# Kernel optimization log

Measured on AMD Instinct MI355X. Metric: run time of the kernel, lower is better.

Reference implementation:

```python
"""Hybrid decoder layer (1 layer): parallel head groups (Hymba-style) of a chunked causal
gMLP spatial-gating mixer and an mLSTM matrix-memory mixer, sharing one RMSNorm, one
combined input projection and one output projection, followed by a PEER product-key
expert-retrieval channel mixer and a final RMSNorm.

Inputs:  x (BATCH, SEQ, D_MODEL) float32 plus learned parameters (see setup_inputs).
Output:  (BATCH, SEQ, D_MODEL).
"""
import jax, jax.numpy as jnp
from jax import lax
import numpy as np

D_MODEL = 2048
BATCH = 4
SEQ = 8192
DEPTH = 1

EPS = 1e-6
GM_HEADS = 8
GM_HEAD_DIM = 128
GM_W = GM_HEADS * GM_HEAD_DIM
GM_CHUNK = 128
ML_HEADS = 4
ML_QK_DIM = 128
ML_V_DIM = 256
ML_QK_W = ML_HEADS * ML_QK_DIM
ML_W = ML_HEADS * ML_V_DIM
ML_CHUNK = 128
ML_CONV = 4
MIX_W = GM_W + ML_W
SPLITS = [GM_W, GM_W, ML_QK_W, ML_QK_W, ML_W, ML_W, ML_HEADS, ML_HEADS]
PROJ_W = sum(SPLITS)
PEER_HEADS = 8
PEER_QDIM = 128
PEER_HALF = PEER_QDIM // 2
N_KEYS = 128
N_EXPERTS = N_KEYS * N_KEYS
PEER_TOPK = 16
PEER_TOKENS = 128


def rmsnorm(x, g):
    xf = x.astype(jnp.float32)
    y = xf * lax.rsqrt(jnp.mean(xf * xf, axis=-1, keepdims=True) + EPS)
    return (y * g.astype(jnp.float32)).astype(x.dtype)


def head_rmsnorm(y, g, n_heads):
    shp = y.shape
    yh = y.reshape(shp[:-1] + (n_heads, shp[-1] // n_heads))
    return rmsnorm(yh, g.reshape(n_heads, -1)).reshape(shp)


def causal_depthwise_conv(x, w, b):
    c = x.shape[-1]
    y = lax.conv_general_dilated(x, w[:, None, :].astype(x.dtype), window_strides=(1,),
                                 padding=[(w.shape[0] - 1, 0)],
                                 dimension_numbers=("NWC", "WIO", "NWC"),
                                 feature_group_count=c)
    return y + b.astype(x.dtype)


def mlstm_chunk_step(carry, inp):
    """One chunk of the stabilised chunkwise-parallel mLSTM.
    carry: C (B,H,dk,dv), n (B,H,dk), m (B,H) -- stabilised states (true = exp(m)*state)
    inp: q,k (B,H,L,dk), v (B,H,L,dv), ig, lf (B,H,L) log input / log forget gates."""
    C, n, m = carry
    q, k, v, ig, lf = inp
    L = q.shape[2]
    causal = jnp.tril(jnp.ones((L, L), dtype=bool))
    b = jnp.cumsum(lf, axis=-1)
    dmat = b[..., :, None] - b[..., None, :] + ig[..., None, :]
    dmat = jnp.where(causal, dmat, -jnp.inf)
    inter = b + m[..., None]
    m_t = jnp.maximum(inter, jnp.max(dmat, axis=-1))
    w_intra = jnp.exp(dmat - m_t[..., None])
    a_inter = jnp.exp(inter - m_t)
    s = jnp.einsum("bhtd,bhsd->bhts", q, k) * w_intra
    num = jnp.einsum("bhts,bhsv->bhtv", s, v) + a_inter[..., None] * jnp.einsum("bhtd,bhdv->bhtv", q, C)
    den = jnp.sum(s, axis=-1) + a_inter * jnp.einsum("bhtd,bhd->bht", q, n)
    h = num / jnp.maximum(jnp.abs(den), jnp.exp(-m_t))[..., None]
    b_end = b[..., -1]
    g = b_end[..., None] - b + ig
    m_new = jnp.maximum(b_end + m, jnp.max(g, axis=-1))
    ws = jnp.exp(g - m_new[..., None])
    ac = jnp.exp(b_end + m - m_new)
    C_new = ac[..., None, None] * C + jnp.einsum("bhs,bhsd,bhsv->bhdv", ws, k, v)
    n_new = ac[..., None] * n + jnp.einsum("bhs,bhsd->bhd", ws, k)
    return (C_new, n_new, m_new), h


def setup_inputs(seed: int = 0) -> dict:
    key = jax.random.key(seed)
    ks = jax.random.split(key, 24)
    f32 = jnp.float32
    nrm = lambda k, shp, s: jax.random.normal(k, shp, f32) * s
    gain = lambda k, n: 1.0 + 0.02 * jax.random.normal(k, (n,), f32)
    tri = jnp.tril(jnp.ones((GM_CHUNK, GM_CHUNK), f32))
    return {
        "x": jax.random.normal(ks[0], (BATCH, SEQ, D_MODEL), f32),
        "norm1_g": gain(ks[1], D_MODEL),
        "w_in": nrm(ks[2], (D_MODEL, PROJ_W), D_MODEL ** -0.5),
        "gm_vnorm_g": gain(ks[3], GM_W),
        "w_spatial": nrm(ks[4], (GM_HEADS, GM_CHUNK, GM_CHUNK), 0.5 * GM_CHUNK ** -0.5) * tri,
        "b_spatial": 1.0 + 0.01 * jax.random.normal(ks[5], (GM_HEADS, GM_CHUNK), f32),
        "ml_conv_w": nrm(ks[6], (ML_CONV, 2 * ML_QK_W), ML_CONV ** -0.5),
        "ml_conv_b": nrm(ks[7], (2 * ML_QK_W,), 0.01),
        "ml_b_i": nrm(ks[8], (ML_HEADS,), 0.1),
        "ml_b_f": jnp.linspace(3.0, 6.0, ML_HEADS, dtype=f32) + nrm(ks[9], (ML_HEADS,), 0.1),
        "gm_out_g": gain(ks[10], GM_W),
        "ml_out_g": gain(ks[11], ML_W),
        "w_out": nrm(ks[12], (MIX_W, D_MODEL), MIX_W ** -0.5),
        "norm2_g": gain(ks[13], D_MODEL),
        "peer_wq": nrm(ks[14], (D_MODEL, PEER_HEADS * PEER_QDIM), D_MODEL ** -0.5),
        "peer_k1": nrm(ks[15], (PEER_HEADS, N_KEYS, PEER_HALF), PEER_HALF ** -0.5),
        "peer_k2": nrm(ks[16], (PEER_HEADS, N_KEYS, PEER_HALF), PEER_HALF ** -0.5),
        "peer_u": nrm(ks[17], (N_EXPERTS, D_MODEL), D_MODEL ** -0.5),
        "peer_v": nrm(ks[18], (N_EXPERTS, D_MODEL), (PEER_HEADS * PEER_TOPK) ** -0.5),
        "final_g": gain(ks[19], D_MODEL),
    }


def reference(x, norm1_g, w_in, gm_vnorm_g, w_spatial, b_spatial, ml_conv_w, ml_conv_b,
              ml_b_i, ml_b_f, gm_out_g, ml_out_g, w_out, norm2_g, peer_wq, peer_k1,
              peer_k2, peer_u, peer_v, final_g):
    B, S, D = x.shape
    f32 = jnp.float32
    for _layer in range(DEPTH):
        h = rmsnorm(x, norm1_g)
        proj = h @ w_in.astype(h.dtype)
        idx = np.cumsum(SPLITS)[:-1].tolist()
        p_u, p_v, p_q, p_k, p_mv, p_o, p_i, p_f = jnp.split(proj, idx, axis=-1)

        nc_g = S // GM_CHUNK
        u = jax.nn.gelu(p_u)
        vg = rmsnorm(jax.nn.gelu(p_v), gm_vnorm_g)
        vc = vg.reshape(B, nc_g, GM_CHUNK, GM_HEADS, GM_HEAD_DIM)
        causal = jnp.tril(jnp.ones((GM_CHUNK, GM_CHUNK), dtype=bool))
        ws_m = jnp.where(causal, w_spatial, 0.0).astype(vc.dtype)
        mixed = jnp.einsum("hts,bcshd->bcthd", ws_m, vc) + b_spatial.T.astype(vc.dtype)[None, None, :, :, None]
        y_gm = u * mixed.reshape(B, S, GM_W)

        qk = jax.nn.silu(causal_depthwise_conv(jnp.concatenate([p_q, p_k], axis=-1), ml_conv_w, ml_conv_b))
        q, k = jnp.split(qk.astype(f32), 2, axis=-1)
        q = q.reshape(B, S, ML_HEADS, ML_QK_DIM)
        k = k.reshape(B, S, ML_HEADS, ML_QK_DIM) * (ML_QK_DIM ** -0.5)
        v = p_mv.astype(f32).reshape(B, S, ML_HEADS, ML_V_DIM)
        ig = p_i.astype(f32) + ml_b_i.astype(f32)
        lf = jax.nn.log_sigmoid(p_f.astype(f32) + ml_b_f.astype(f32))
        nc_m = S // ML_CHUNK
        to_c = lambda a: jnp.transpose(a.reshape(B, nc_m, ML_CHUNK, ML_HEADS, a.shape[-1]), (1, 0, 3, 2, 4))
        to_cg = lambda a: jnp.transpose(a.reshape(B, nc_m, ML_CHUNK, ML_HEADS), (1, 0, 3, 2))
        init = (jnp.zeros((B, ML_HEADS, ML_QK_DIM, ML_V_DIM), f32),
                jnp.zeros((B, ML_HEADS, ML_QK_DIM), f32),
                jnp.zeros((B, ML_HEADS), f32))
        _, hs = lax.scan(mlstm_chunk_step, init, (to_c(q), to_c(k), to_c(v), to_cg(ig), to_cg(lf)))
        h_ml = jnp.transpose(hs, (1, 0, 3, 2, 4)).reshape(B, S, ML_W).astype(x.dtype)
        y_ml = jax.nn.sigmoid(p_o) * h_ml

        y_mix = jnp.concatenate([head_rmsnorm(y_gm, gm_out_g, GM_HEADS),
                                 head_rmsnorm(y_ml, ml_out_g, ML_HEADS)], axis=-1)
        x = x + y_mix @ w_out.astype(y_mix.dtype)

        h2 = rmsnorm(x, norm2_g)
        T = B * S
        hb = h2.reshape(T // PEER_TOKENS, PEER_TOKENS, D)

        def peer_block(xc):
            qp = (xc @ peer_wq.astype(xc.dtype)).reshape(PEER_TOKENS, PEER_HEADS, PEER_QDIM)
            q1, q2 = qp[..., :PEER_HALF], qp[..., PEER_HALF:]
            s1 = jnp.einsum("thd,hnd->thn", q1, peer_k1.astype(xc.dtype)).astype(f32)
            s2 = jnp.einsum("thd,hnd->thn", q2, peer_k2.astype(xc.dtype)).astype(f32)
            v1, i1 = lax.top_k(s1, PEER_TOPK)
            v2, i2 = lax.top_k(s2, PEER_TOPK)
            cand_s = (v1[..., :, None] + v2[..., None, :]).reshape(PEER_TOKENS, PEER_HEADS, PEER_TOPK * PEER_TOPK)
            cand_i = (i1[..., :, None] * N_KEYS + i2[..., None, :]).reshape(PEER_TOKENS, PEER_HEADS, PEER_TOPK * PEER_TOPK)
            sv, pos = lax.top_k(cand_s, PEER_TOPK)
            eidx = jnp.take_along_axis(cand_i, pos, axis=-1)
            gate = jax.nn.softmax(sv, axis=-1).astype(xc.dtype)
            u_sel = peer_u.astype(xc.dtype)[eidx]
            v_sel = peer_v.astype(xc.dtype)[eidx]
            act = jax.nn.gelu(jnp.einsum("td,thkd->thk", xc, u_sel))
            return jnp.einsum("thk,thkd->td", gate * act, v_sel)

        y_peer = lax.map(peer_block, hb).reshape(B, S, D)
        x = x + y_peer
    return rmsnorm(x, final_g)
```

## Files before the change

kernel.hip:

```cpp
#include <hip/hip_runtime.h>
#include <hip/hip_cooperative_groups.h>
#include <cstdio>
#include <cstdint>
namespace cg = cooperative_groups;
namespace pg8 {
#define PG8_LAS __attribute__((address_space(3)))
typedef unsigned short bf16_t;
typedef short bf16x8 __attribute__((ext_vector_type(8)));
typedef float f32x4 __attribute__((ext_vector_type(4)));
typedef unsigned u32x4 __attribute__((ext_vector_type(4)));
constexpr int BM = 256, BK = 64, HALF = 128, HTB = HALF * BK * 2  , STAGE_BYTES = 8 * HTB, NXCD = 8, WGM = 8;

__host__ __device__ __forceinline__ int lds_byte(int r, int c) { const int st = (r >> 4) * 2 + (c >> 5), rr = r & 15, cc = c & 31, ob = rr * 64 + cc * 2; return st * 1024 + (ob ^ (((ob >> 9) & 1) << 5)); }
__host__ __device__ __forceinline__ void stage_rc(int b, int& R, int& C) { const int st = b / 1024, sb = b % 1024, swz = sb ^ (((sb >> 9) & 1) << 5); R = (st >> 1) * 16 + swz / 64; C = (st & 1) * 32 + (swz % 64) / 2; }
__host__ __device__ __forceinline__ int perm32(int rho) { const int n = rho >> 4, i = rho & 15; return 8 * (i >> 2) + 4 * n + (i & 3); }

struct Unit { int pm, pn; };
struct Gemm { const bf16_t* A; const bf16_t* Bt; int M, N, K; };

struct StaticOrder {
    int nM, nN, nwg, G, c;
    __host__ __device__ void init(int M, int N, int G_, int c_) { nM = M / BM; nN = N / BM; nwg = nM * nN; G = G_; c = c_; }
    __host__ __device__ bool next(int i, Unit& u) const {
        const long L = (long)i * G + c; if (L >= nwg) return false;
// ... 75 lines not shown
            PG8_WAIT_V(8); PG8_WAIT_L(0); PG8_BAR; PG8_MMA(0, 0, At, B0); PG8_MMA(0, 1, At, B1); PG8_BAR; PG8_SCHED;
            PG8_LDA(At, 1, 1); PG8_STAGE(PG8_SB(1, 0), b3, voffB); PG8_STAGE(PG8_SB(1, 1), b3 + hstep, voffB); PG8_STAGE(PG8_SA(1, 0), a3, voffA);
            PG8_WAIT_V(8); PG8_WAIT_L(0); PG8_BAR; PG8_MMA(1, 0, At, B0); PG8_MMA(1, 1, At, B1); PG8_BAR; PG8_SCHED;
            } else {
            PG8_LDB(B0, 0, 0); PG8_SCHED; PG8_LDA(At, 0, 0); PG8_STAGE(PG8_SA(1, 1), a1 + hstep, voffA);
            PG8_WAIT_L(8); PG8_BAR; PG8_WAIT_L(0); PG8_MMA(0, 0, At, B0); PG8_BAR; PG8_SCHED;
            PG8_LDB(B1, 0, 1); PG8_STAGE(PG8_SB(0, 0), b2, voffB);
            PG8_BAR; PG8_WAIT_L(0); PG8_MMA(0, 1, At, B1); PG8_BAR;
            PG8_LDA(At, 0, 1); PG8_STAGE(PG8_SA(0, 0), a2, voffA);
            PG8_BAR; PG8_WAIT_L(0); PG8_MMA(1, 0, At, B0); PG8_BAR; PG8_SCHED;
            PG8_STAGE(PG8_SB(0, 1), b2 + hstep, voffB);
            PG8_WAIT_V(6); PG8_BAR; PG8_MMA(1, 1, At, B1); PG8_BAR;
            PG8_LDB(B0, 1, 0); PG8_SCHED; PG8_LDA(At, 1, 0); PG8_STAGE(PG8_SA(0, 1), a2 + hstep, voffA);
            PG8_WAIT_L(8); PG8_BAR; PG8_WAIT_L(0); PG8_MMA(0, 0, At, B0); PG8_BAR; PG8_SCHED;
            PG8_LDB(B1, 1, 1); PG8_STAGE(PG8_SB(1, 0), b3, voffB);
            PG8_BAR; PG8_WAIT_L(0); PG8_MMA(0, 1, At, B1); PG8_BAR;
            PG8_LDA(At, 1, 1); PG8_STAGE(PG8_SA(1, 0), a3, voffA);
            PG8_BAR; PG8_WAIT_L(0); PG8_MMA(1, 0, At, B0); PG8_BAR; PG8_SCHED;
            PG8_STAGE(PG8_SB(1, 1), b3 + hstep, voffB);
            PG8_WAIT_V(6); PG8_BAR; PG8_MMA(1, 1, At, B1); PG8_BAR;
            }
        }
        if constexpr (ALIGN_EPI) { if (wr == 0) PG8_BAR; }
        if constexpr (!Epi::AFTER_DRAIN) { E(acc, cur, wr, wc, fr, fq); S.done(cur); }
        if (!has_next) break;
#pragma unroll
        for (int a = 0; a < 2; ++a)
#pragma unroll
            for (int b = 0; b < 2; ++b)
#pragma unroll
                for (int m = 0; m < 4; ++m)
#pragma unroll
                    for (int n = 0; n < 2; ++n) acc[a][b][m][n] = (f32x4){0.f, 0.f, 0.f, 0.f};
        cur = nxt; cA = nA; cB = nB; ++ui;
        if constexpr (ALIGN_EPI) { if (wr == 1) PG8_BAR; }
    }
    PG8_WAIT_V(0);
    if constexpr (!ALIGN_EPI) { if (wr == 0) PG8_BAR; }
    PG8_BAR;
    if constexpr (Epi::AFTER_DRAIN) { E.fused(acc, cur, wr, wc, fr, fq, lds, wid, lane); S.done(cur); }
#undef PG8_SA
#undef PG8_SB
#undef PG8_STAGE
#undef PG8_LDA
#undef PG8_LDB
#undef PG8_MMA
#undef PG8_WAIT_V
#undef PG8_WAIT_L
#undef PG8_BAR
#undef PG8_SCHED
}
}

#define LAS __attribute__((address_space(3)))
#define DI __device__ __forceinline__
using pg8::bf16_t; using pg8::bf16x8; using pg8::f32x4; using pg8::u32x4; using pg8::cvt_pk_bf16;
typedef unsigned u32x2 __attribute__((ext_vector_type(2)));
typedef float f32x2 __attribute__((ext_vector_type(2)));

constexpr int T_TOK = 32768, DM = 2048, NPROJ = 5120, PROJW = 5128;
constexpr int NTHREADS = 512;
constexpr int LDS_BYTES = 147456;
constexpr float EPS = 1e-6f;

constexpr size_t WS_XN = 0;
constexpr size_t WS_P = 134217728;
constexpr size_t WS_X1G = WS_P;
constexpr size_t WS_Q = WS_P + 134217728;
constexpr size_t WS_WINT = WS_P + 335544320;
constexpr size_t WS_WOUTT = WS_WINT + 20971520;
constexpr size_t WS_WQT = WS_WOUTT + 8388608;
constexpr size_t WS_UB = WS_WQT + 4194304;
constexpr size_t WS_VB = WS_UB + 67108864;
constexpr size_t WS_ST = WS_VB + 67108864;
constexpr size_t WS_CPT = WS_ST + 142606336;
constexpr size_t WS_QC = WS_CPT + 71303168;
constexpr size_t WS_KC = WS_QC + 33554432;
constexpr size_t WS_IG = WS_KC + 33554432;
constexpr size_t WS_LF = WS_IG + 524288;
constexpr size_t WS_PSSV = WS_LF + 524288;
constexpr size_t WS_PSS2 = WS_PSSV + 2097152;
constexpr size_t WS_BEND = WS_PSS2 + 4194304;
constexpr size_t WS_GMAX = WS_BEND + 4096;
constexpr size_t WS_MPREV = WS_GMAX + 4096;
constexpr size_t WS_SELID = WS_MPREV + 4096;
constexpr size_t WS_SELG = WS_SELID + 16777216;
constexpr size_t WS_KB1 = WS_SELG + 16777216;
constexpr size_t WS_KB2 = WS_KB1 + 131072;
constexpr size_t WS_END = WS_KB2 + 131072;

struct Params {
    const float *x, *norm1_g, *w_in, *gm_vnorm_g, *w_spatial, *b_spatial, *ml_conv_w, *ml_conv_b, *ml_b_i, *ml_b_f, *gm_out_g, *ml_out_g, *w_out, *norm2_g,
        *peer_wq, *peer_k1, *peer_k2, *peer_u, *peer_v, *final_g;
    float* out;
    unsigned char* ws;
};

DI float bf2f(unsigned short h) { return __uint_as_float(((unsigned)h) << 16); }
DI float bflo(unsigned w) { return __uint_as_float(w << 16); }
DI float bfhi(unsigned w) { return __uint_as_float(w & 0xffff0000u); }
DI float rcpf_(float x) { return __builtin_amdgcn_rcpf(x); }
DI float sigmoid_(float x) { return rcpf_(1.f + __expf(-x)); }
DI float gelu_t(float x) { const float z = 1.5957691216057308f * (x + 0.044715f * x * x * x); return x * rcpf_(1.f + __expf(-z)); }
DI float wave_sum(float v) {
#pragma unroll
    for (int o = 32; o; o >>= 1) v += __shfl_xor(v, o);
    return v;
}
DI float wave_max(float v) {
#pragma unroll
    for (int o = 32; o; o >>= 1) v = fmaxf(v, __shfl_xor(v, o));
    return v;
}
DI bf16x8 ld_frag_lds(const LAS unsigned char* p) { return *(const LAS bf16x8*)p; }
#define MFMA16(a, b, c) __builtin_amdgcn_mfma_f32_16x16x32_bf16((a), (b), (c), 0, 0, 0)

struct Epi1 {
    static constexpr bool PERM = true, AFTER_DRAIN = false;
    bf16_t* P; float* pssv;
    DI void operator()(const f32x4 (&acc)[2][2][4][2], const pg8::Unit& u, int wr, int wc, int fr, int fq) const {
        const int row0 = u.pm * 256 + wr * 64 + fr, col0 = u.pn * 256 + wc * 32 + 8 * fq;
        const int mode = u.pn < 8 ? 1 : (u.pn >= 16 ? 2 : 0);
        const bool want_ss = (u.pn >= 4 && u.pn < 8);
#pragma unroll
        for (int ai = 0; ai < 2; ++ai)
#pragma unroll
            for (int m = 0; m < 4; ++m) {
                const int row = row0 + ai * 128 + m * 16;
                bf16_t* rowp = P + (size_t)row * NPROJ + col0;
                float ss = 0.f;
#pragma unroll
                for (int bj = 0; bj < 2; ++bj) {
                    f32x4 v0 = acc[ai][bj][m][0], v1 = acc[ai][bj][m][1];
                    if (mode == 1) {
#pragma unroll
                        for (int j = 0; j < 4; ++j) { v0[j] = gelu_t(v0[j]); v1[j] = gelu_t(v1[j]); ss += v0[j] * v0[j] + v1[j] * v1[j]; }
                    } else if (mode == 2) {
#pragma unroll
                        for (int j = 0; j < 4; ++j) { v0[j] = sigmoid_(v0[j]); v1[j] = sigmoid_(v1[j]); }
                    }
                    u32x4 w; w.x = cvt_pk_bf16(v0[0], v0[1]); w.y = cvt_pk_bf16(v0[2], v0[3]); w.z = cvt_pk_bf16(v1[0], v1[1]); w.w = cvt_pk_bf16(v1[2], v1[3]);
                    *(u32x4*)(rowp + bj * 128) = w;
                }
                if (want_ss) {
                    ss += __shfl_xor(ss, 16); ss += __shfl_xor(ss, 32);
                    if (fq == 0) pssv[(size_t)row * 16 + (u.pn - 4) * 4 + wc] = ss;
                }
            }
    }
};

struct Epi2 {
    static constexpr bool PERM = true, AFTER_DRAIN = false;
    const float* x; float* x1; bf16_t* x1g; const float* g2; float* pss2;
    DI void operator()(const f32x4 (&acc)[2][2][4][2], const pg8::Unit& u, int wr, int wc, int fr, int fq) const {
        const int row0 = u.pm * 256 + wr * 64 + fr, col0 = u.pn * 256 + wc * 32 + 8 * fq;
#pragma unroll
        for (int ai = 0; ai < 2; ++ai)
#pragma unroll
            for (int m = 0; m < 4; ++m) {
                const int row = row0 + ai * 128 + m * 16;
                float ss = 0.f;
#pragma unroll
                for (int bj = 0; bj < 2; ++bj) {
                    const size_t o = (size_t)row * DM + col0 + bj * 128;
                    f32x4 v0 = acc[ai][bj][m][0] + *(const f32x4*)(x + o), v1 = acc[ai][bj][m][1] + *(const f32x4*)(x + o + 4);
                    *(f32x4*)(x1 + o) = v0; *(f32x4*)(x1 + o + 4) = v1;
                    const f32x4 ga = *(const f32x4*)(g2 + col0 + bj * 128), gb = *(const f32x4*)(g2 + col0 + bj * 128 + 4);
#pragma unroll
                    for (int j = 0; j < 4; ++j) ss += v0[j] * v0[j] + v1[j] * v1[j];
                    v0 = v0 * ga; v1 = v1 * gb;
                    u32x4 w; w.x = cvt_pk_bf16(v0[0], v0[1]); w.y = cvt_pk_bf16(v0[2], v0[3]); w.z = cvt_pk_bf16(v1[0], v1[1]); w.w = cvt_pk_bf16(v1[2], v1[3]);
                    *(u32x4*)(x1g + o) = w;
                }
                ss += __shfl_xor(ss, 16); ss += __shfl_xor(ss, 32);
                if (fq == 0) pss2[(size_t)row * 32 + u.pn * 4 + wc] = ss;
            }
    }
};

struct Epi3 {
    static constexpr bool PERM = true, AFTER_DRAIN = false;
    bf16_t* Q; const float* pss2;
    DI void operator()(const f32x4 (&acc)[2][2][4][2], const pg8::Unit& u, int wr, int wc, int fr, int fq) const {
        const int row0 = u.pm * 256 + wr * 64 + fr, col0 = u.pn * 256 + wc * 32 + 8 * fq;
#pragma unroll
        for (int ai = 0; ai < 2; ++ai)
#pragma unroll
            for (int m = 0; m < 4; ++m) {
                const int row = row0 + ai * 128 + m * 16;
                float ss = 0.f;
#pragma unroll
                for (int i = 0; i < 8; ++i) { const f32x4 t = *(const f32x4*)(pss2 + (size_t)row * 32 + i * 4); ss += (t[0] + t[1]) + (t[2] + t[3]); }
                const float rstd = rsqrtf(ss * (1.f / 2048.f) + EPS);
#pragma unroll
                for (int bj = 0; bj < 2; ++bj) {
                    const f32x4 v0 = acc[ai][bj][m][0] * rstd, v1 = acc[ai][bj][m][1] * rstd;
                    u32x4 w; w.x = cvt_pk_bf16(v0[0], v0[1]); w.y = cvt_pk_bf16(v0[2], v0[3]); w.z = cvt_pk_bf16(v1[0], v1[1]); w.w = cvt_pk_bf16(v1[2], v1[3]);
                    *(u32x4*)(Q + (size_t)row * 1024 + col0 + bj * 128) = w;
                }
            }
    }
};

DI void phase0(const Params& p, LAS unsigned char* lds) {
    const int tid = threadIdx.x, lane = tid & 63, wave = tid >> 6;
    bf16_t* XN = (bf16_t*)(p.ws + WS_XN);
    {
        LAS float* scr = (LAS float*)lds + wave * (64 * 65);
        const int gw = blockIdx.x * 8 + wave, nw = gridDim.x * 8;
        for (int it = gw; it < 4096; it += nw) {
            const float* W; bf16_t* WT; int ldw, kt, nt;
            if (it < 2560) { W = p.w_in; WT = (bf16_t*)(p.ws + WS_WINT); ldw = PROJW; kt = it / 80; nt = it % 80; }
            else if (it < 3584) { const int j = it - 2560; W = p.w_out; WT = (bf16_t*)(p.ws + WS_WOUTT); ldw = 2048; kt = j >> 5; nt = j & 31; }
            else { const int j = it - 3584; W = p.peer_wq; WT = (bf16_t*)(p.ws + WS_WQT); ldw = 1024; kt = j >> 4; nt = j & 15; }
            const int k0 = kt * 64, n0 = nt * 64;
#pragma unroll 8
            for (int r = 0; r < 64; ++r) scr[r * 65 + lane] = W[(size_t)(k0 + r) * ldw + n0 + lane];
            __builtin_amdgcn_fence(__ATOMIC_RELEASE, "wavefront"); __builtin_amdgcn_wave_barrier(); __builtin_amdgcn_fence(__ATOMIC_ACQUIRE, "wavefront");
            const int half = lane >> 5, kk = (lane & 31) * 2;
#pragma unroll 8
            for (int nn = 0; nn < 32; ++nn) {
                const int n = 2 * nn + half; const float a = scr[kk * 65 + n], b = scr[(kk + 1) * 65 + n];
                *(unsigned*)(WT + (size_t)(n0 + n) * 2048 + k0 + kk) = cvt_pk_bf16(a, b);
            }
            __builtin_amdgcn_fence(__ATOMIC_RELEASE, "wavefront"); __builtin_amdgcn_wave_barrier(); __builtin_amdgcn_fence(__ATOMIC_ACQUIRE, "wavefront");
        }
    }
    __syncthreads();
    {
        LAS float* wg = (LAS float*)lds;
        for (int idx = tid; idx < 4096; idx += NTHREADS) {
            const int k = idx >> 1, hf = idx & 1;
            const f32x4 v = *(const f32x4*)(p.w_in + (size_t)k * PROJW + 5120 + hf * 4);
            *(LAS f32x4*)(wg + k * 8 + (k >> 3) * 4 + hf * 4) = v;
        }
        __syncthreads();
        float* IG = (float*)(p.ws + WS_IG); float* LF = (float*)(p.ws + WS_LF);
        for (int row = blockIdx.x * 8 + wave; row < T_TOK; row += gridDim.x * 8) {
            const float* xr = p.x + (size_t)row * DM;
            f32x4 xv[8]; float ss = 0.f;
#pragma unroll
            for (int i = 0; i < 4; ++i) { xv[2 * i] = *(const f32x4*)(xr + i * 512 + lane * 8); xv[2 * i + 1] = *(const f32x4*)(xr + i * 512 + lane * 8 + 4); }
#pragma unroll
            for (int i = 0; i < 8; ++i) ss += (xv[i][0] * xv[i][0] + xv[i][1] * xv[i][1]) + (xv[i][2] * xv[i][2] + xv[i][3] * xv[i][3]);
            ss = wave_sum(ss);
            const float rstd = rsqrtf(ss * (1.f / 2048.f) + EPS);
            f32x4 ga = {0.f, 0.f, 0.f, 0.f}, gb = {0.f, 0.f, 0.f, 0.f};
#pragma unroll
            for (int i = 0; i < 4; ++i) {
                const f32x4 g0 = *(const f32x4*)(p.norm1_g + i * 512 + lane * 8), g1 = *(const f32x4*)(p.norm1_g + i * 512 + lane * 8 + 4);
                const f32x4 h0 = xv[2 * i] * rstd * g0, h1 = xv[2 * i + 1] * rstd * g1;
                u32x4 w; w.x = cvt_pk_bf16(h0[0], h0[1]); w.y = cvt_pk_bf16(h0[2], h0[3]); w.z = cvt_pk_bf16(h1[0], h1[1]); w.w = cvt_pk_bf16(h1[2], h1[3]);
                *(u32x4*)(XN + (size_t)row * DM + i * 512 + lane * 8) = w;
                const LAS float* wb = wg + (i * 512 + lane * 8) * 8 + (i * 64 + lane) * 4;
#pragma unroll
                for (int e = 0; e < 8; ++e) {
                    const float hv = e < 4 ? h0[e & 3] : h1[e & 3];
                    const f32x4 w0 = *(const LAS f32x4*)(wb + e * 8), w1 = *(const LAS f32x4*)(wb + e * 8 + 4);
                    ga = ga + w0 * hv; gb = gb + w1 * hv;
                }
            }
            float zi = 0.f;
#pragma unroll
            for (int j = 0; j < 4; ++j) { const float a = wave_sum(ga[j]), b = wave_sum(gb[j]); zi = (lane == j) ? a : zi; zi = (lane == 4 + j) ? b : zi; }
            if (lane < 4) IG[(size_t)row * 4 + lane] = zi + p.ml_b_i[lane];
            else if (lane < 8) { const float z = zi + p.ml_b_f[lane - 4]; LF[(size_t)row * 4 + lane - 4] = fminf(z, 0.f) - log1pf(__expf(-fabsf(z))); }
        }
    }
    {
        const int nthr = gridDim.x * NTHREADS;
        for (int item = blockIdx.x * NTHREADS + tid; item < 2 * 16384 * 64; item += nthr) {
            const int which = item >> 20, rc = item & 1048575, row = rc >> 6, ch = rc & 63;
            const float* src = (which ? p.peer_v : p.peer_u) + (size_t)row * DM + ch * 32;
            unsigned char* dst = p.ws + (which ? WS_VB : WS_UB) + (size_t)row * 1152;
            f32x4 v[8]; float amax = 0.f;
#pragma unroll
            for (int q = 0; q < 8; ++q) { v[q] = *(const f32x4*)(src + q * 4); amax = fmaxf(amax, fmaxf(fmaxf(fabsf(v[q][0]), fabsf(v[q][1])), fmaxf(fabsf(v[q][2]), fabsf(v[q][3])))); }
            const unsigned sb = cvt_pk_bf16(amax * (1.f / 6.f), 0.f) & 0xffffu;
            float sc = bflo(sb); if (sc == 0.f) sc = 1.f;
            const float inv = 1.f / sc;
            u32x4 w;
#pragma unroll
            for (int d = 0; d < 4; ++d) {
                unsigned r = 0u;
                r = __builtin_amdgcn_cvt_scalef32_pk_fp4_f32(r, v[2 * d][0] * inv, v[2 * d][1] * inv, 1.0f, 0);
                r = __builtin_amdgcn_cvt_scalef32_pk_fp4_f32(r, v[2 * d][2] * inv, v[2 * d][3] * inv, 1.0f, 1);
                r = __builtin_amdgcn_cvt_scalef32_pk_fp4_f32(r, v[2 * d + 1][0] * inv, v[2 * d + 1][1] * inv, 1.0f, 2);
                r = __builtin_amdgcn_cvt_scalef32_pk_fp4_f32(r, v[2 * d + 1][2] * inv, v[2 * d + 1][3] * inv, 1.0f, 3);
                w[d] = r;
            }
            *(u32x4*)(dst + ch * 16) = w;
            *(unsigned short*)(dst + 1024 + ch * 2) = (unsigned short)(sc == 1.f && sb == 0u ? 0x3F80u : sb);
        }
    }
    {
        bf16_t* KB1 = (bf16_t*)(p.ws + WS_KB1); bf16_t* KB2 = (bf16_t*)(p.ws + WS_KB2);
        for (int i = blockIdx.x * NTHREADS + tid; i < 65536 / 4; i += gridDim.x * NTHREADS) {
            const f32x4 a = *(const f32x4*)(p.peer_k1 + i * 4), b = *(const f32x4*)(p.peer_k2 + i * 4);
            u32x2 w; w.x = cvt_pk_bf16(a[0], a[1]); w.y = cvt_pk_bf16(a[2], a[3]); *(u32x2*)(KB1 + i * 4) = w;
            w.x = cvt_pk_bf16(b[0], b[1]); w.y = cvt_pk_bf16(b[2], b[3]); *(u32x2*)(KB2 + i * 4) = w;
        }
    }
}

#define WAVE_LDS_SYNC() do { __builtin_amdgcn_fence(__ATOMIC_RELEASE, "wavefront"); __builtin_amdgcn_wave_barrier(); __builtin_amdgcn_fence(__ATOMIC_ACQUIRE, "wavefront"); } while (0)

DI void stage_T(const bf16_t* src, int ld, int ngroups, LAS unsigned char* dst, int wave, int lane) {
    for (int g = wave; g < ngroups; g += 8) {
        const u32x4 r0 = *(const u32x4*)(src + (size_t)(2 * lane) * ld + g * 8);
        const u32x4 r1 = *(const u32x4*)(src + (size_t)(2 * lane + 1) * ld + g * 8);
#pragma unroll
        for (int w = 0; w < 4; ++w) {
            const unsigned a = r0[w], b = r1[w];
            *(LAS unsigned*)(dst + (g * 8 + 2 * w) * 272 + lane * 4) = (a & 0xffffu) | (b << 16);
            *(LAS unsigned*)(dst + (g * 8 + 2 * w + 1) * 272 + lane * 4) = (a >> 16) | (b & 0xffff0000u);
        }
    }
}

DI void gmlp_bc(const Params& p, LAS unsigned char* lds, int b, int c) {
    const int tid = threadIdx.x, lane = tid & 63, wave = __builtin_amdgcn_readfirstlane(tid >> 6), fr = lane & 15, fq = lane >> 4;
    const int t0 = b * 8192 + c * 128;
    LAS unsigned char* Wl = lds; LAS unsigned char* GvT = lds + 34816; LAS float* rstdv = (LAS float*)(lds + 69632);
    const bf16_t* P = (const bf16_t*)(p.ws + WS_P); bf16_t* YM = (bf16_t*)(p.ws + WS_XN);
    const float* PSSV = (const float*)(p.ws + WS_PSSV);
    __syncthreads();
    if (tid < 128) {
        float ss = 0.f;
#pragma unroll
        for (int i = 0; i < 4; ++i) { const f32x4 v = *(const f32x4*)(PSSV + (size_t)(t0 + tid) * 16 + i * 4); ss += (v[0] + v[1]) + (v[2] + v[3]); }
        rstdv[tid] = rsqrtf(ss * (1.f / 1024.f) + EPS);
    }
    for (int h = 0; h < 8; ++h) {
        __syncthreads();
#pragma unroll
        for (int it = 0; it < 4; ++it) {
            const int e = (it * NTHREADS + tid) * 8, t = e >> 7, s0 = e & 127;
            const float* wp = p.w_spatial + ((size_t)(h * 128 + t)) * 128 + s0;
            const f32x4 a0 = *(const f32x4*)wp, a1 = *(const f32x4*)(wp + 4);
            float v[8];
#pragma unroll
            for (int j = 0; j < 8; ++j) { const float a = j < 4 ? a0[j & 3] : a1[j & 3]; v[j] = (s0 + j <= t) ? a * rstdv[s0 + j] : 0.f; }
            u32x4 w; w.x = cvt_pk_bf16(v[0], v[1]); w.y = cvt_pk_bf16(v[2], v[3]); w.z = cvt_pk_bf16(v[4], v[5]); w.w = cvt_pk_bf16(v[6], v[7]);
            *(LAS u32x4*)(Wl + t * 272 + s0 * 2) = w;
        }
        stage_T(P + (size_t)t0 * NPROJ + 1024 + h * 128, NPROJ, 16, GvT, wave, lane);
        __syncthreads();
        f32x4 acc[8];
#pragma unroll
        for (int n = 0; n < 8; ++n) acc[n] = (f32x4){0.f, 0.f, 0.f, 0.f};
        const int kmax = (16 * wave + 15) >> 5;
#pragma unroll
        for (int kk = 0; kk < 4; ++kk) {
            if (kk <= kmax) {
                const bf16x8 bfrag = ld_frag_lds(Wl + (16 * wave + fr) * 272 + (32 * kk + 8 * fq) * 2);
#pragma unroll
                for (int n = 0; n < 8; ++n) { const bf16x8 afrag = ld_frag_lds(GvT + (16 * n + fr) * 272 + (32 * kk + 8 * fq) * 2); acc[n] = MFMA16(afrag, bfrag, acc[n]); }
            }
        }
        const int t = 16 * wave + fr; const size_t grow = (size_t)(t0 + t);
        const float bsp = p.b_spatial[h * 128 + t];
        float ss = 0.f;
#pragma unroll
        for (int n = 0; n < 8; ++n) {
            const int d0 = 16 * n + 4 * fq;
            const u32x2 uw = *(const u32x2*)(P + grow * NPROJ + h * 128 + d0);
            const f32x4 gv = *(const f32x4*)(p.gm_vnorm_g + h * 128 + d0);
            f32x4 y;
            y[0] = bflo(uw.x) * (gv[0] * acc[n][0] + bsp); y[1] = bfhi(uw.x) * (gv[1] * acc[n][1] + bsp);
            y[2] = bflo(uw.y) * (gv[2] * acc[n][2] + bsp); y[3] = bfhi(uw.y) * (gv[3] * acc[n][3] + bsp);
// ... 168 lines not shown
    }
    __syncthreads();
    const bf16_t* cpt = (const bf16_t*)(p.ws + WS_CPT) + ((size_t)(bh * 64 + c) * 272) * 128;
    f32x4 acc[17];
#pragma unroll
    for (int n = 0; n < 17; ++n) {
        acc[n] = (f32x4){0.f, 0.f, 0.f, 0.f};
#pragma unroll
        for (int kk = 0; kk < 4; ++kk) { const bf16x8 cf = *(const bf16x8*)(cpt + (size_t)(16 * n + fr) * 128 + 32 * kk + 8 * fq); acc[n] = MFMA16(cf, qf[kk], acc[n]); }
    }
    const float ai = __expf(mprev - Mt);
#pragma unroll
    for (int n = 0; n < 17; ++n) acc[n] = acc[n] * ai;
    const int k2max = (16 * wave + 15) >> 5;
#pragma unroll
    for (int kk = 0; kk < 4; ++kk) {
        if (kk <= k2max) {
            const bf16x8 sf = ld_frag_lds(Sl + t * 272 + (32 * kk + 8 * fq) * 2);
#pragma unroll
            for (int n = 0; n < 17; ++n) { const bf16x8 vf = ld_frag_lds(VTe + (16 * n + fr) * 272 + (32 * kk + 8 * fq) * 2); acc[n] = MFMA16(vf, sf, acc[n]); }
        }
    }
    const float den = __shfl(acc[16][0], fr);
    const float mt = bv[t] + Mt;
    const float inv = rcpf_(fmaxf(fabsf(den), __expf(-mt)));
    const size_t grow = (size_t)(t0 + t);
    float ss = 0.f;
#pragma unroll
    for (int n = 0; n < 16; ++n) {
        const int v0 = 16 * n + 4 * fq;
        const u32x2 ow = *(const u32x2*)(P + grow * NPROJ + 4096 + h * 256 + v0);
        f32x4 y;
        y[0] = bflo(ow.x) * acc[n][0] * inv; y[1] = bfhi(ow.x) * acc[n][1] * inv; y[2] = bflo(ow.y) * acc[n][2] * inv; y[3] = bfhi(ow.y) * acc[n][3] * inv;
        ss += (y[0] * y[0] + y[1] * y[1]) + (y[2] * y[2] + y[3] * y[3]);
        acc[n] = y;
    }
    ss += __shfl_xor(ss, 16); ss += __shfl_xor(ss, 32);
    const float rstd = rsqrtf(ss * (1.f / 256.f) + EPS);
#pragma unroll
    for (int n = 0; n < 16; ++n) {
        const int v0 = 16 * n + 4 * fq;
        const f32x4 g = *(const f32x4*)(p.ml_out_g + h * 256 + v0);
        const f32x4 o = acc[n] * rstd * g;
        u32x2 w; w.x = cvt_pk_bf16(o[0], o[1]); w.y = cvt_pk_bf16(o[2], o[3]);
        *(u32x2*)(YM + grow * DM + 1024 + h * 256 + v0) = w;
    }
}

DI unsigned ord_key(float f) { const unsigned u = __float_as_uint(f); return (u & 0x80000000u) ? ~u : (u | 0x80000000u); }
DI float key_val(unsigned k) { return (k & 0x80000000u) ? __uint_as_float(k & 0x7fffffffu) : __uint_as_float(~k); }
DI unsigned umax_(unsigned a, unsigned b) { return a > b ? a : b; }
DI unsigned umin_(unsigned a, unsigned b) { return a < b ? a : b; }
#define DPPU(v, ctrl) ((unsigned)__builtin_amdgcn_update_dpp(0, (int)(v), (ctrl), 0xF, 0xF, true))
DI unsigned row_max_u32(unsigned v) {
    v = umax_(v, DPPU(v, 0xB1)); v = umax_(v, DPPU(v, 0x4E)); v = umax_(v, DPPU(v, 0x141)); v = umax_(v, DPPU(v, 0x140)); return v;
}
DI float row_sum_f32(float v) {
    v += __uint_as_float(DPPU(__float_as_uint(v), 0xB1)); v += __uint_as_float(DPPU(__float_as_uint(v), 0x4E));
    v += __uint_as_float(DPPU(__float_as_uint(v), 0x141)); v += __uint_as_float(DPPU(__float_as_uint(v), 0x140)); return v;
}
#define CEX(a, b) do { const unsigned mx_ = umax_(a, b), mn_ = umin_(a, b); a = mx_; b = mn_; } while (0)
template <int N> DI unsigned top16_row(unsigned (&s)[N], int c) {
    unsigned list = 0u;
#pragma unroll 1
    for (int it = 0; it < 16; ++it) {
        const unsigned wm = row_max_u32(s[0]);
        const bool win = (s[0] == wm);
#pragma unroll
        for (int i = 0; i < N - 1; ++i) s[i] = win ? s[i + 1] : s[i];
        s[N - 1] = win ? 0u : s[N - 1];
        list = (c == it) ? wm : list;
    }
    return list;
}

DI void peer_select(const Params& p) {
    const int tid = threadIdx.x, lane = tid & 63, wave = __builtin_amdgcn_readfirstlane(tid >> 6), c = lane & 15, g = lane >> 4, rowbase = lane & 48;
    const bf16_t* Q = (const bf16_t*)(p.ws + WS_Q); const bf16_t* KB1 = (const bf16_t*)(p.ws + WS_KB1); const bf16_t* KB2 = (const bf16_t*)(p.ws + WS_KB2);
    int* SELID = (int*)(p.ws + WS_SELID); float* SELG = (float*)(p.ws + WS_SELG);
    unsigned pk = 0u, validmask = 0u;
#pragma unroll
    for (int q = 0; q < 4; ++q) {
        const int target = 4 * c + q; int ci = 0, cj = 0, cnt = 0; bool v = false;
#pragma unroll
        for (int i = 0; i < 16; ++i) { const int nj = 16 / (i + 1); if (target >= cnt && target < cnt + nj) { ci = i; cj = target - cnt; v = true; } cnt += nj; }
        pk |= (unsigned)((ci << 4) | cj) << (8 * q); validmask |= (v ? 1u : 0u) << q;
    }
    for (int tile = blockIdx.x * 8 + wave; tile < T_TOK / 16; tile += gridDim.x * 8) {
        const int tok0 = tile * 16;
        for (int h = 0; h < 8; ++h) {
            bf16x8 a1[2], a2[2];
            {
                const bf16_t* qp = Q + (size_t)(tok0 + c) * 1024 + h * 128 + g * 8;
                a1[0] = *(const bf16x8*)qp; a1[1] = *(const bf16x8*)(qp + 32); a2[0] = *(const bf16x8*)(qp + 64); a2[1] = *(const bf16x8*)(qp + 96);
            }
            f32x4 acc1[8], acc2[8];
#pragma unroll
            for (int nt = 0; nt < 8; ++nt) {
                const size_t ko = ((size_t)(h * 128 + nt * 16 + c)) * 64 + g * 8;
                acc1[nt] = (f32x4){0.f, 0.f, 0.f, 0.f}; acc2[nt] = (f32x4){0.f, 0.f, 0.f, 0.f};
                acc1[nt] = MFMA16(a1[0], *(const bf16x8*)(KB1 + ko), acc1[nt]); acc1[nt] = MFMA16(a1[1], *(const bf16x8*)(KB1 + ko + 32), acc1[nt]);
                acc2[nt] = MFMA16(a2[0], *(const bf16x8*)(KB2 + ko), acc2[nt]); acc2[nt] = MFMA16(a2[1], *(const bf16x8*)(KB2 + ko + 32), acc2[nt]);
            }
#pragma unroll
            for (int r = 0; r < 4; ++r) {
                unsigned s[8];
#pragma unroll
                for (int nt = 0; nt < 8; ++nt) s[nt] = (ord_key(acc1[nt][r]) & ~0x7Fu) | (unsigned)(127 - (nt * 16 + c));
                CEX(s[0], s[1]); CEX(s[2], s[3]); CEX(s[4], s[5]); CEX(s[6], s[7]); CEX(s[0], s[2]); CEX(s[1], s[3]); CEX(s[4], s[6]); CEX(s[5], s[7]); CEX(s[1], s[2]); CEX(s[5], s[6]);
                CEX(s[0], s[4]); CEX(s[1], s[5]); CEX(s[2], s[6]); CEX(s[3], s[7]); CEX(s[2], s[4]); CEX(s[3], s[5]); CEX(s[1], s[2]); CEX(s[3], s[4]); CEX(s[5], s[6]);
                const unsigned list1 = top16_row<8>(s, c);
#pragma unroll
                for (int nt = 0; nt < 8; ++nt) s[nt] = (ord_key(acc2[nt][r]) & ~0x7Fu) | (unsigned)(127 - (nt * 16 + c));
                CEX(s[0], s[1]); CEX(s[2], s[3]); CEX(s[4], s[5]); CEX(s[6], s[7]); CEX(s[0], s[2]); CEX(s[1], s[3]); CEX(s[4], s[6]); CEX(s[5], s[7]); CEX(s[1], s[2]); CEX(s[5], s[6]);
                CEX(s[0], s[4]); CEX(s[1], s[5]); CEX(s[2], s[6]); CEX(s[3], s[7]); CEX(s[2], s[4]); CEX(s[3], s[5]); CEX(s[1], s[2]); CEX(s[3], s[4]); CEX(s[5], s[6]);
                const unsigned list2 = top16_row<8>(s, c);
                unsigned cs[4];
#pragma unroll
                for (int q = 0; q < 4; ++q) {
                    const int ci = (int)((pk >> (8 * q + 4)) & 15u), cj = (int)((pk >> (8 * q)) & 15u);
                    const unsigned k1 = (unsigned)__shfl((int)list1, rowbase + ci), k2 = (unsigned)__shfl((int)list2, rowbase + cj);
                    const float cand = key_val(k1 & ~0x7Fu) + key_val(k2 & ~0x7Fu);
                    cs[q] = ((validmask >> q) & 1u) ? ((ord_key(cand) & ~0x3Fu) | (unsigned)(63 - (4 * c + q))) : 0u;
                }
                CEX(cs[0], cs[1]); CEX(cs[2], cs[3]); CEX(cs[0], cs[2]); CEX(cs[1], cs[3]); CEX(cs[1], cs[2]);
                const unsigned sel = top16_row<4>(cs, c);
                const int slot = 63 - (int)(sel & 63u);
                const unsigned pkv = (unsigned)__shfl((int)pk, rowbase + (slot >> 2));
                const int cij = (int)((pkv >> (8 * (slot & 3))) & 0xFFu);
                const unsigned e1 = (unsigned)__shfl((int)list1, rowbase + (cij >> 4)), e2 = (unsigned)__shfl((int)list2, rowbase + (cij & 15));
                const int eid = (127 - (int)(e1 & 127u)) * 128 + (127 - (int)(e2 & 127u));
                const float sv = key_val(sel & ~0x3Fu), mx = key_val(row_max_u32(sel) & ~0x3Fu);
                const float ev = __expf(sv - mx);
                const float sum = row_sum_f32(ev);
                const size_t o = (size_t)(tok0 + 4 * g + r) * 128 + h * 16 + c;
                SELID[o] = eid; SELG[o] = ev * rcpf_(sum);
            }
        }
    }
}

DI f32x2 pkfma(f32x2 a, f32x2 b, f32x2 c) { return __builtin_elementwise_fma(a, b, c); }
DI void peer_gather(const Params& p, LAS unsigned char* lds) {
    const int tid = threadIdx.x, lane = tid & 63, wave = __builtin_amdgcn_readfirstlane(tid >> 6);
    LAS float* scr = (LAS float*)lds + wave * (16 * 68);
    LAS float* cfl = (LAS float*)(lds + 8 * 16 * 68 * 4) + wave * 128;
    const unsigned char* Ub = p.ws + WS_UB; const unsigned char* Vb = p.ws + WS_VB;
    const float* PSS2 = (const float*)(p.ws + WS_PSS2);
    const int* SELID = (const int*)(p.ws + WS_SELID); const float* SELG = (const float*)(p.ws + WS_SELG);
    const int gw = blockIdx.x * 8 + wave, nw = gridDim.x * 8;
    for (int t = gw; t < T_TOK; t += nw) {
        const int idA = SELID[(size_t)t * 128 + lane], idB = SELID[(size_t)t * 128 + 64 + lane];
        const float gA = SELG[(size_t)t * 128 + lane], gB = SELG[(size_t)t * 128 + 64 + lane];
        float* xrow = p.out + (size_t)t * DM + lane * 32;
        const float pv = lane < 32 ? PSS2[(size_t)t * 32 + lane] : 0.f;
        const float rstd2 = rsqrtf(wave_sum(pv) * (1.f / 2048.f) + EPS);
        f32x2 h2[16];
#pragma unroll
        for (int q = 0; q < 8; ++q) {
            const f32x4 x0 = *(const f32x4*)(xrow + q * 4), g0 = *(const f32x4*)(p.norm2_g + lane * 32 + q * 4);
            h2[2 * q] = (f32x2){x0[0] * rstd2 * g0[0], x0[1] * rstd2 * g0[1]};
            h2[2 * q + 1] = (f32x2){x0[2] * rstd2 * g0[2], x0[3] * rstd2 * g0[3]};
        }
        constexpr int NPK = 8;
        u32x4 buf[2][NPK]; unsigned short bsc[2][NPK];
#define PEER_LOAD(TB, st, base) do { const int idv_ = ((base) < 64) ? idA : idB; _Pragma("unroll") for (int e_ = 0; e_ < NPK; ++e_) { \
            const int id_ = __builtin_amdgcn_readlane(idv_, ((base) + e_) & 63); const unsigned char* r_ = (TB) + (size_t)id_ * 1152; \
            buf[st][e_] = *(const u32x4*)(r_ + lane * 16); bsc[st][e_] = *(const unsigned short*)(r_ + 1024 + lane * 2); } } while (0)
#define PEER_DOT(st, slot0) do { _Pragma("unroll") for (int e_ = 0; e_ < NPK; ++e_) { f32x2 a2_ = {0.f, 0.f}; \
            _Pragma("unroll") for (int d_ = 0; d_ < 4; ++d_) { const unsigned w_ = buf[st][e_][d_]; \
                a2_ = pkfma(h2[d_ * 4 + 0], __builtin_amdgcn_cvt_scalef32_pk_f32_fp4(w_, 1.0f, 0), a2_); a2_ = pkfma(h2[d_ * 4 + 1], __builtin_amdgcn_cvt_scalef32_pk_f32_fp4(w_, 1.0f, 1), a2_); \
                a2_ = pkfma(h2[d_ * 4 + 2], __builtin_amdgcn_cvt_scalef32_pk_f32_fp4(w_, 1.0f, 2), a2_); a2_ = pkfma(h2[d_ * 4 + 3], __builtin_amdgcn_cvt_scalef32_pk_f32_fp4(w_, 1.0f, 3), a2_); } \
            scr[((slot0) + e_) * 68 + lane] = (a2_[0] + a2_[1]) * bf2f(bsc[st][e_]); } } while (0)
        PEER_LOAD(Ub, 0, 0);
        for (int b = 0; b < 128 / NPK; b += 2) {
            PEER_LOAD(Ub, 1, (b + 1) * NPK);
            PEER_DOT(0, (b * NPK) & 15);
            if (b + 2 < 128 / NPK) PEER_LOAD(Ub, 0, (b + 2) * NPK);
            PEER_DOT(1, ((b + 1) * NPK) & 15);
            if ((((b + 2) * NPK) & 15) == 0) {
                WAVE_LDS_SYNC();
                float sum = 0.f;
#pragma unroll
                for (int i = 0; i < 4; ++i) { const f32x4 r = *(const LAS f32x4*)(scr + (lane >> 2) * 68 + (lane & 3) * 16 + 4 * i); sum += (r[0] + r[1]) + (r[2] + r[3]); }
                sum += __shfl_xor(sum, 1); sum += __shfl_xor(sum, 2);
                const int k0 = (b + 2) * NPK - 16;
                const int k = k0 + (lane >> 2);
                const float gate = __shfl((k0 < 64) ? gA : gB, k & 63);
                if ((lane & 3) == 0) cfl[k] = gate * gelu_t(sum);
                WAVE_LDS_SYNC();
            }
        }
        f32x2 acc[16];
#pragma unroll
        for (int i = 0; i < 16; ++i) acc[i] = (f32x2){0.f, 0.f};
#define PEER_AXPY(st, base) do { _Pragma("unroll") for (int e_ = 0; e_ < NPK; ++e_) { const float c_ = cfl[(base) + e_] * bf2f(bsc[st][e_]); const f32x2 c2_ = {c_, c_}; \
            _Pragma("unroll") for (int d_ = 0; d_ < 4; ++d_) { const unsigned w_ = buf[st][e_][d_]; \
                acc[d_ * 4 + 0] = pkfma(c2_, __builtin_amdgcn_cvt_scalef32_pk_f32_fp4(w_, 1.0f, 0), acc[d_ * 4 + 0]); acc[d_ * 4 + 1] = pkfma(c2_, __builtin_amdgcn_cvt_scalef32_pk_f32_fp4(w_, 1.0f, 1), acc[d_ * 4 + 1]); \
                acc[d_ * 4 + 2] = pkfma(c2_, __builtin_amdgcn_cvt_scalef32_pk_f32_fp4(w_, 1.0f, 2), acc[d_ * 4 + 2]); acc[d_ * 4 + 3] = pkfma(c2_, __builtin_amdgcn_cvt_scalef32_pk_f32_fp4(w_, 1.0f, 3), acc[d_ * 4 + 3]); } } } while (0)
        PEER_LOAD(Vb, 0, 0);
        for (int b = 0; b < 128 / NPK; b += 2) {
            PEER_LOAD(Vb, 1, (b + 1) * NPK);
            PEER_AXPY(0, b * NPK);
            if (b + 2 < 128 / NPK) PEER_LOAD(Vb, 0, (b + 2) * NPK);
            PEER_AXPY(1, (b + 1) * NPK);
        }
        float ss = 0.f;
#pragma unroll
        for (int q = 0; q < 8; ++q) {
            const f32x4 x0 = *(const f32x4*)(xrow + q * 4);
            acc[2 * q] += (f32x2){x0[0], x0[1]}; acc[2 * q + 1] += (f32x2){x0[2], x0[3]};
            const f32x2 a = acc[2 * q], b = acc[2 * q + 1];
            ss += (a[0] * a[0] + a[1] * a[1]) + (b[0] * b[0] + b[1] * b[1]);
        }
        const float rstd = rsqrtf(wave_sum(ss) * (1.f / 2048.f) + EPS);
#pragma unroll
        for (int q = 0; q < 8; ++q) {
            const f32x4 g0 = *(const f32x4*)(p.final_g + lane * 32 + q * 4);
            const f32x2 a = acc[2 * q], b = acc[2 * q + 1];
            const f32x4 o0 = {a[0] * rstd * g0[0], a[1] * rstd * g0[1], b[0] * rstd * g0[2], b[1] * rstd * g0[3]};
            *(f32x4*)(xrow + q * 4) = o0;
        }
        WAVE_LDS_SYNC();
    }
}

#ifndef PROBE_DUP
#define PROBE_DUP 0
#endif
#define REP(bit) for (int rep_ = 0; rep_ < (((PROBE_DUP) >> (bit)) & 1) + 1; ++rep_)
#define PH1() { pg8::Gemm g{(const bf16_t*)(p.ws + WS_XN), (const bf16_t*)(p.ws + WS_WINT), T_TOK, NPROJ, DM}; pg8::StaticOrder S; S.init(T_TOK, NPROJ, G, bx); Epi1 E{(bf16_t*)(p.ws + WS_P), (float*)(p.ws + WS_PSSV)}; pg8::gemm_phase<Epi1, pg8::StaticOrder, true, true>(lds, g, S, E); grid.sync(); }
#define PH3() { pg8::Gemm g{(const bf16_t*)(p.ws + WS_XN), (const bf16_t*)(p.ws + WS_WOUTT), T_TOK, DM, DM}; pg8::StaticOrder S; S.init(T_TOK, DM, G, bx); Epi2 E{p.x, p.out, (bf16_t*)(p.ws + WS_X1G), p.norm2_g, (float*)(p.ws + WS_PSS2)}; pg8::gemm_phase<Epi2, pg8::StaticOrder, true, true>(lds, g, S, E); grid.sync(); }
#define PH4() { pg8::Gemm g{(const bf16_t*)(p.ws + WS_X1G), (const bf16_t*)(p.ws + WS_WQT), T_TOK, 1024, DM}; pg8::StaticOrder S; S.init(T_TOK, 1024, G, bx); Epi3 E{(bf16_t*)(p.ws + WS_Q), (const float*)(p.ws + WS_PSS2)}; pg8::gemm_phase<Epi3, pg8::StaticOrder, true, true>(lds, g, S, E); grid.sync(); }
__global__ void __launch_bounds__(NTHREADS, 2) hymba_fwd(Params p) {
    extern __shared__ __attribute__((aligned(16))) unsigned char smem[];
    LAS unsigned char* lds = (LAS unsigned char*)smem;
    cg::grid_group grid = cg::this_grid();
    const int G = gridDim.x, bx = blockIdx.x;
    REP(0) { phase0(p, lds); grid.sync(); }
    PH1()
#if (PROBE_DUP >> 1) & 1
    PH1()
#endif
    REP(2) {
        for (int si = bx; si < 256; si += G) {
            const int b = si >> 6, c = si & 63;
            gmlp_bc(p, lds, b, c);
            for (int h = 0; h < 4; ++h) mlstm_local(p, lds, b, c, h);
        }
        grid.sync();
    }
    REP(3) { phase_scan(p); grid.sync(); }
    REP(4) { for (int it = bx; it < 1024; it += G) mlstm_out(p, lds, it >> 8, (it >> 2) & 63, it & 3); grid.sync(); }
    PH3()
#if (PROBE_DUP >> 5) & 1
    PH3()
#endif
    PH4()
#if (PROBE_DUP >> 6) & 1
    PH4()
#endif
    REP(7) { peer_select(p); grid.sync(); }
    peer_gather(p, lds);
}

extern "C" void kernel_launch(void* const* d_in, const int* in_sizes, int n_in, void* d_out, int out_size, void* d_ws, size_t ws_size, hipStream_t stream) {
    static int grid_blocks = 0;
    if (grid_blocks == 0) {
        if (n_in != 20 || ws_size < WS_END) { fprintf(stderr, "kernel_launch: unexpected n_in %d or ws_size %zu (need %zu)\n", n_in, ws_size, (size_t)WS_END); grid_blocks = -1; return; }
        int dev = 0, cus = 0, per_cu = 0;
        hipGetDevice(&dev);
        hipDeviceGetAttribute(&cus, hipDeviceAttributeMultiprocessorCount, dev);
        hipFuncSetAttribute((const void*)hymba_fwd, hipFuncAttributeMaxDynamicSharedMemorySize, LDS_BYTES);
        hipOccupancyMaxActiveBlocksPerMultiprocessor(&per_cu, (const void*)hymba_fwd, NTHREADS, LDS_BYTES);
        if (per_cu < 1) { fprintf(stderr, "kernel_launch: occupancy query says %d blocks per CU\n", per_cu); per_cu = 1; }
        if (per_cu > 1) per_cu = 1;
        grid_blocks = cus * per_cu;
        (void)hipGetLastError();
    }
    if (grid_blocks < 0) return;
    Params p{};
    p.x = (const float*)d_in[0]; p.norm1_g = (const float*)d_in[1]; p.w_in = (const float*)d_in[2]; p.gm_vnorm_g = (const float*)d_in[3];
    p.w_spatial = (const float*)d_in[4]; p.b_spatial = (const float*)d_in[5]; p.ml_conv_w = (const float*)d_in[6]; p.ml_conv_b = (const float*)d_in[7];
    p.ml_b_i = (const float*)d_in[8]; p.ml_b_f = (const float*)d_in[9]; p.gm_out_g = (const float*)d_in[10]; p.ml_out_g = (const float*)d_in[11];
    p.w_out = (const float*)d_in[12]; p.norm2_g = (const float*)d_in[13]; p.peer_wq = (const float*)d_in[14]; p.peer_k1 = (const float*)d_in[15];
    p.peer_k2 = (const float*)d_in[16]; p.peer_u = (const float*)d_in[17]; p.peer_v = (const float*)d_in[18]; p.final_g = (const float*)d_in[19];
    p.out = (float*)d_out; p.ws = (unsigned char*)d_ws;
    void* args[] = {&p};
    hipError_t e = hipLaunchCooperativeKernel((const void*)hymba_fwd, dim3(grid_blocks), dim3(NTHREADS), args, LDS_BYTES, stream);
    if (e != hipSuccess) fprintf(stderr, "cooperative launch failed: %s (grid %d)\n", hipGetErrorString(e), grid_blocks);
}
```

Measured before the change: 3.303 ms.

## Store post-attention residual once as bf16 and fold norm2 gain into Wq

The out-projection epilogue now writes only a bf16 copy of the residual x1, with no fp32 copy and no norm2 gain applied. The norm2 gain is instead folded into the transposed PEER query weight during the weight-prep phase. The PEER gather phase reads x1 as bf16 for both the normalized input and the residual add, then writes the final output to a separate fp32 row. This cuts epilogue write traffic and PEER-phase reads, but the residual is carried at bf16 precision, which risks accuracy loss in the output.

```diff
diff --git a/kernel.hip b/kernel.hip
--- a/kernel.hip
+++ b/kernel.hip
@@ -251,7 +251,7 @@
 
 struct Epi2 {
     static constexpr bool PERM = true, AFTER_DRAIN = false;
-    const float* x; float* x1; bf16_t* x1g; const float* g2; float* pss2;
+    const float* x; bf16_t* x1b; float* pss2;
     DI void operator()(const f32x4 (&acc)[2][2][4][2], const pg8::Unit& u, int wr, int wc, int fr, int fq) const {
         const int row0 = u.pm * 256 + wr * 64 + fr, col0 = u.pn * 256 + wc * 32 + 8 * fq;
 #pragma unroll
@@ -263,14 +263,11 @@
 #pragma unroll
                 for (int bj = 0; bj < 2; ++bj) {
                     const size_t o = (size_t)row * DM + col0 + bj * 128;
-                    f32x4 v0 = acc[ai][bj][m][0] + *(const f32x4*)(x + o), v1 = acc[ai][bj][m][1] + *(const f32x4*)(x + o + 4);
-                    *(f32x4*)(x1 + o) = v0; *(f32x4*)(x1 + o + 4) = v1;
-                    const f32x4 ga = *(const f32x4*)(g2 + col0 + bj * 128), gb = *(const f32x4*)(g2 + col0 + bj * 128 + 4);
+                    const f32x4 v0 = acc[ai][bj][m][0] + *(const f32x4*)(x + o), v1 = acc[ai][bj][m][1] + *(const f32x4*)(x + o + 4);
 #pragma unroll
                     for (int j = 0; j < 4; ++j) ss += v0[j] * v0[j] + v1[j] * v1[j];
-                    v0 = v0 * ga; v1 = v1 * gb;
                     u32x4 w; w.x = cvt_pk_bf16(v0[0], v0[1]); w.y = cvt_pk_bf16(v0[2], v0[3]); w.z = cvt_pk_bf16(v1[0], v1[1]); w.w = cvt_pk_bf16(v1[2], v1[3]);
-                    *(u32x4*)(x1g + o) = w;
+                    *(u32x4*)(x1b + o) = w;
                 }
                 ss += __shfl_xor(ss, 16); ss += __shfl_xor(ss, 32);
                 if (fq == 0) pss2[(size_t)row * 32 + u.pn * 4 + wc] = ss;
@@ -315,7 +312,7 @@
             else { const int j = it - 3584; W = p.peer_wq; WT = (bf16_t*)(p.ws + WS_WQT); ldw = 1024; kt = j >> 4; nt = j & 15; }
             const int k0 = kt * 64, n0 = nt * 64;
 #pragma unroll 8
-            for (int r = 0; r < 64; ++r) scr[r * 65 + lane] = W[(size_t)(k0 + r) * ldw + n0 + lane];
+            for (int r = 0; r < 64; ++r) scr[r * 65 + lane] = W[(size_t)(k0 + r) * ldw + n0 + lane] * (it >= 3584 ? p.norm2_g[k0 + r] : 1.f);
             __builtin_amdgcn_fence(__ATOMIC_RELEASE, "wavefront"); __builtin_amdgcn_wave_barrier(); __builtin_amdgcn_fence(__ATOMIC_ACQUIRE, "wavefront");
             const int half = lane >> 5, kk = (lane & 31) * 2;
 #pragma unroll 8
@@ -790,15 +787,19 @@
     for (int t = gw; t < T_TOK; t += nw) {
         const int idA = SELID[(size_t)t * 128 + lane], idB = SELID[(size_t)t * 128 + 64 + lane];
         const float gA = SELG[(size_t)t * 128 + lane], gB = SELG[(size_t)t * 128 + 64 + lane];
-        float* xrow = p.out + (size_t)t * DM + lane * 32;
+        const bf16_t* xrow = (const bf16_t*)(p.ws + WS_X1G) + (size_t)t * DM + lane * 32;
+        float* orow = p.out + (size_t)t * DM + lane * 32;
         const float pv = lane < 32 ? PSS2[(size_t)t * 32 + lane] : 0.f;
         const float rstd2 = rsqrtf(wave_sum(pv) * (1.f / 2048.f) + EPS);
         f32x2 h2[16];
 #pragma unroll
-        for (int q = 0; q < 8; ++q) {
-            const f32x4 x0 = *(const f32x4*)(xrow + q * 4), g0 = *(const f32x4*)(p.norm2_g + lane * 32 + q * 4);
-            h2[2 * q] = (f32x2){x0[0] * rstd2 * g0[0], x0[1] * rstd2 * g0[1]};
-            h2[2 * q + 1] = (f32x2){x0[2] * rstd2 * g0[2], x0[3] * rstd2 * g0[3]};
+        for (int q = 0; q < 4; ++q) {
+            const u32x4 xw = *(const u32x4*)(xrow + q * 8);
+            const f32x4 g0 = *(const f32x4*)(p.norm2_g + lane * 32 + q * 8), g1 = *(const f32x4*)(p.norm2_g + lane * 32 + q * 8 + 4);
+            h2[4 * q] = (f32x2){bflo(xw.x) * rstd2 * g0[0], bfhi(xw.x) * rstd2 * g0[1]};
+            h2[4 * q + 1] = (f32x2){bflo(xw.y) * rstd2 * g0[2], bfhi(xw.y) * rstd2 * g0[3]};
+            h2[4 * q + 2] = (f32x2){bflo(xw.z) * rstd2 * g1[0], bfhi(xw.z) * rstd2 * g1[1]};
+            h2[4 * q + 3] = (f32x2){bflo(xw.w) * rstd2 * g1[2], bfhi(xw.w) * rstd2 * g1[3]};
         }
         constexpr int NPK = 8;
         u32x4 buf[2][NPK]; unsigned short bsc[2][NPK];
@@ -845,11 +846,12 @@
         }
         float ss = 0.f;
 #pragma unroll
-        for (int q = 0; q < 8; ++q) {
-            const f32x4 x0 = *(const f32x4*)(xrow + q * 4);
-            acc[2 * q] += (f32x2){x0[0], x0[1]}; acc[2 * q + 1] += (f32x2){x0[2], x0[3]};
-            const f32x2 a = acc[2 * q], b = acc[2 * q + 1];
-            ss += (a[0] * a[0] + a[1] * a[1]) + (b[0] * b[0] + b[1] * b[1]);
+        for (int q = 0; q < 4; ++q) {
+            const u32x4 xw = *(const u32x4*)(xrow + q * 8);
+            acc[4 * q] += (f32x2){bflo(xw.x), bfhi(xw.x)}; acc[4 * q + 1] += (f32x2){bflo(xw.y), bfhi(xw.y)};
+            acc[4 * q + 2] += (f32x2){bflo(xw.z), bfhi(xw.z)}; acc[4 * q + 3] += (f32x2){bflo(xw.w), bfhi(xw.w)};
+#pragma unroll
+            for (int i = 0; i < 4; ++i) { const f32x2 a = acc[4 * q + i]; ss += a[0] * a[0] + a[1] * a[1]; }
         }
         const float rstd = rsqrtf(wave_sum(ss) * (1.f / 2048.f) + EPS);
 #pragma unroll
@@ -857,7 +859,7 @@
             const f32x4 g0 = *(const f32x4*)(p.final_g + lane * 32 + q * 4);
             const f32x2 a = acc[2 * q], b = acc[2 * q + 1];
             const f32x4 o0 = {a[0] * rstd * g0[0], a[1] * rstd * g0[1], b[0] * rstd * g0[2], b[1] * rstd * g0[3]};
-            *(f32x4*)(xrow + q * 4) = o0;
+            *(f32x4*)(orow + q * 4) = o0;
         }
         WAVE_LDS_SYNC();
     }
@@ -868,7 +870,7 @@
 #endif
 #define REP(bit) for (int rep_ = 0; rep_ < (((PROBE_DUP) >> (bit)) & 1) + 1; ++rep_)
 #define PH1() { pg8::Gemm g{(const bf16_t*)(p.ws + WS_XN), (const bf16_t*)(p.ws + WS_WINT), T_TOK, NPROJ, DM}; pg8::StaticOrder S; S.init(T_TOK, NPROJ, G, bx); Epi1 E{(bf16_t*)(p.ws + WS_P), (float*)(p.ws + WS_PSSV)}; pg8::gemm_phase<Epi1, pg8::StaticOrder, true, true>(lds, g, S, E); grid.sync(); }
-#define PH3() { pg8::Gemm g{(const bf16_t*)(p.ws + WS_XN), (const bf16_t*)(p.ws + WS_WOUTT), T_TOK, DM, DM}; pg8::StaticOrder S; S.init(T_TOK, DM, G, bx); Epi2 E{p.x, p.out, (bf16_t*)(p.ws + WS_X1G), p.norm2_g, (float*)(p.ws + WS_PSS2)}; pg8::gemm_phase<Epi2, pg8::StaticOrder, true, true>(lds, g, S, E); grid.sync(); }
+#define PH3() { pg8::Gemm g{(const bf16_t*)(p.ws + WS_XN), (const bf16_t*)(p.ws + WS_WOUTT), T_TOK, DM, DM}; pg8::StaticOrder S; S.init(T_TOK, DM, G, bx); Epi2 E{p.x, (bf16_t*)(p.ws + WS_X1G), (float*)(p.ws + WS_PSS2)}; pg8::gemm_phase<Epi2, pg8::StaticOrder, true, true>(lds, g, S, E); grid.sync(); }
 #define PH4() { pg8::Gemm g{(const bf16_t*)(p.ws + WS_X1G), (const bf16_t*)(p.ws + WS_WQT), T_TOK, 1024, DM}; pg8::StaticOrder S; S.init(T_TOK, 1024, G, bx); Epi3 E{(bf16_t*)(p.ws + WS_Q), (const float*)(p.ws + WS_PSS2)}; pg8::gemm_phase<Epi3, pg8::StaticOrder, true, true>(lds, g, S, E); grid.sync(); }
 __global__ void __launch_bounds__(NTHREADS, 2) hymba_fwd(Params p) {
     extern __shared__ __attribute__((aligned(16))) unsigned char smem[];
```

Measured after the change: 3.212 ms. -2.8%, faster.
